# Kernel optimization log

Measured on AMD Instinct MI355X. Metric: run time of the kernel, lower is better.

Reference implementation:

```python
import jax, jax.numpy as jnp
from jax import lax

D_MODEL = 1024
BATCH = 2
SEQ = 8192
DEPTH = 2
DEC_BATCH = 128
DEC_SEQ = 8
PAST_LEN = 8192

RWKV_HEAD = 64
RWKV_HEADS = D_MODEL // RWKV_HEAD
DECAY_LORA = 64
ICL_LORA = 64
GN_EPS = 64e-5
ATT_HEAD_DIM = 64
ATT_HEADS = D_MODEL // ATT_HEAD_DIM
ATT_KV_HEADS = 4
ATT_GROUP = ATT_HEADS // ATT_KV_HEADS
WINDOW = 128
BLOCK = WINDOW
ATT_SCALE = ATT_HEAD_DIM ** -0.5
NEG = -1e30
N_A = (DEPTH + 1) // 2
N_B = DEPTH // 2
ALPHA = (2 * DEPTH) ** 0.25
BETA = (8 * DEPTH) ** -0.25
LN_EPS = 1e-5


def layer_norm(x, g, b):
    xf = x.astype(jnp.float32)
    mu = jnp.mean(xf, -1, keepdims=True)
    var = jnp.mean(jnp.square(xf - mu), -1, keepdims=True)
    return ((xf - mu) * lax.rsqrt(var + LN_EPS) * g.astype(jnp.float32) + b.astype(jnp.float32)).astype(x.dtype)


def rwkv7_mixer(x, shift_prev, wkv0, mu, w_in, w0, w1, w2, a0, a1, a2, k_k, k_a, r_k, gn_g, gn_b, w_out):
    B, T, D = x.shape
    H, N = RWKV_HEADS, RWKV_HEAD
    f32 = jnp.float32
    x_prev = jnp.concatenate([shift_prev[:, None, :].astype(x.dtype), x[:, :-1]], axis=1)
    xx = x_prev - x
    xs = x[None] + xx[None] * mu[:, None, None, :]
    rkvg = jnp.einsum('pbtd,pde->pbte', xs[:4], w_in)
    r, k, v, g = rkvg[0], rkvg[1], rkvg[2], rkvg[3]
    wl = (w0 + jnp.tanh(xs[4] @ w1) @ w2).astype(f32)
    decay = jnp.exp(-jnp.exp(-jax.nn.softplus(-wl) - 0.5))
    a = jax.nn.sigmoid((a0 + (xs[5] @ a1) @ a2).astype(f32))
    heads = lambda t: t.reshape(B, T, H, N)
    kk = heads(k.astype(f32) * k_k.astype(f32))
    kk = kk / jnp.maximum(jnp.sqrt(jnp.sum(kk * kk, -1, keepdims=True)), 1e-12)
    kf = k.astype(f32) * (1.0 + (a - 1.0) * k_a.astype(f32))
    rh, kh, vh, ah, wh = heads(r.astype(f32)), heads(kf), heads(v.astype(f32)), heads(a), heads(decay)
    seq = (jnp.moveaxis(rh, 1, 0), jnp.moveaxis(wh, 1, 0), jnp.moveaxis(kh, 1, 0),
           jnp.moveaxis(vh, 1, 0), jnp.moveaxis(kk, 1, 0), jnp.moveaxis(kk * ah, 1, 0))

    def step(S, inp):
        r_t, w_t, k_t, v_t, kk_t, b_t = inp
        sa = jnp.einsum('bhvk,bhk->bhv', S, kk_t)
        S = S * w_t[:, :, None, :] - sa[..., None] * b_t[:, :, None, :] + v_t[..., None] * k_t[:, :, None, :]
        return S, jnp.einsum('bhvk,bhk->bhv', S, r_t)

    S_fin, ys = lax.scan(step, wkv0.astype(f32), seq)
    y = jnp.moveaxis(ys, 0, 1)
    m = jnp.mean(y, -1, keepdims=True)
    var = jnp.mean(jnp.square(y - m), -1, keepdims=True)
    y = (y - m) * lax.rsqrt(var + GN_EPS) * gn_g.astype(f32).reshape(H, N) + gn_b.astype(f32).reshape(H, N)
    y = y + jnp.sum(rh * kh * r_k.astype(f32), -1, keepdims=True) * vh
    out = (y.reshape(B, T, D).astype(x.dtype) * jax.nn.silu(g)) @ w_out
    return out, x[:, -1], S_fin.astype(x.dtype)


def swa_project(x, w_in):
    B, T, _ = x.shape
    HQ, HKV = ATT_HEADS * ATT_HEAD_DIM, ATT_KV_HEADS * ATT_HEAD_DIM
    z = x @ w_in
    q = z[..., :HQ].reshape(B, T, ATT_KV_HEADS, ATT_GROUP, ATT_HEAD_DIM)
    k = z[..., HQ:HQ + HKV].reshape(B, T, ATT_KV_HEADS, ATT_HEAD_DIM)
    v = z[..., HQ + HKV:HQ + 2 * HKV].reshape(B, T, ATT_KV_HEADS, ATT_HEAD_DIM)
    gate = z[..., HQ + 2 * HKV:]
    return q, k, v, gate


def alibi_slopes():
    h = jnp.arange(1, ATT_HEADS + 1, dtype=jnp.float32)
    return jnp.exp2(-8.0 * h / ATT_HEADS).reshape(ATT_KV_HEADS, ATT_GROUP)


def window_attend(q, k, v, q_pos, k_pos, sinks):
    s = jnp.einsum('bnqhgd,bnshd->bnhgqs', q, k, preferred_element_type=jnp.float32) * ATT_SCALE
    dist = q_pos[:, :, None] - k_pos[:, None, :]
    live = (dist >= 0) & (dist < WINDOW) & (k_pos[:, None, :] >= 0)
    s = s - alibi_slopes()[None, None, :, :, None, None] * dist.astype(jnp.float32)[None, :, None, None]
    s = jnp.where(live[None, :, None, None], s, NEG)
    sink = jnp.broadcast_to(sinks.astype(jnp.float32).reshape(ATT_KV_HEADS, ATT_GROUP)[None, None, :, :, None, None],
                            s.shape[:-1] + (1,))
    p = jax.nn.softmax(jnp.concatenate([s, sink], -1), axis=-1)[..., :-1]
    return jnp.einsum('bnhgqs,bnshd->bnqhgd', p.astype(v.dtype), v)


def swa_prompt(x, w_in, sinks, w_out):
    B, T, _ = x.shape
    nb = T // BLOCK
    q, k, v, gate = swa_project(x, w_in)
    qb = q.reshape(B, nb, BLOCK, ATT_KV_HEADS, ATT_GROUP, ATT_HEAD_DIM)
    kb = k.reshape(B, nb, BLOCK, ATT_KV_HEADS, ATT_HEAD_DIM)
    vb = v.reshape(B, nb, BLOCK, ATT_KV_HEADS, ATT_HEAD_DIM)
    band = lambda t: jnp.concatenate([jnp.concatenate([jnp.zeros_like(t[:, :1]), t[:, :-1]], 1), t], 2)
    pos = jnp.arange(T, dtype=jnp.int32).reshape(nb, BLOCK)
    k_pos = jnp.concatenate([pos - BLOCK, pos], 1)
    o = window_attend(qb, band(kb), band(vb), pos, k_pos, sinks).reshape(B, T, -1)
    out = (o * jax.nn.silu(gate)) @ w_out
    keep = min(WINDOW, T)
    return out, k[:, T - keep:], v[:, T - keep:]


def swa_sample(x, buf_k, buf_v, w_in, sinks, w_out):
    B, T, _ = x.shape
    wb = buf_k.shape[1]
    q, k, v, gate = swa_project(x, w_in)
    keys = jnp.concatenate([buf_k.astype(k.dtype), k], 1)
    vals = jnp.concatenate([buf_v.astype(v.dtype), v], 1)
    q_pos = PAST_LEN + jnp.arange(T, dtype=jnp.int32)
    k_pos = jnp.concatenate([PAST_LEN - wb + jnp.arange(wb, dtype=jnp.int32), q_pos])
    o = window_attend(q[:, None], keys[:, None], vals[:, None], q_pos[None], k_pos[None], sinks)[:, 0]
    out = (o.reshape(B, T, -1) * jax.nn.silu(gate)) @ w_out
    return out, keys[:, T:], vals[:, T:]


def setup_inputs(seed: int = 0) -> dict:
    key = jax.random.key(seed)
    ks = jax.random.split(key, 26)
    f32 = jnp.float32
    D, H, N = D_MODEL, RWKV_HEADS, RWKV_HEAD
    HQ, HKV = ATT_HEADS * ATT_HEAD_DIM, ATT_KV_HEADS * ATT_HEAD_DIM
    wb = min(WINDOW, PAST_LEN)
    nrm = lambda k, shape, s: s * jax.random.normal(k, shape, f32)
    att_cols = jnp.concatenate([jnp.ones((HQ + HKV,), f32), jnp.full((HKV,), BETA, f32), jnp.ones((HQ,), f32)])
    return {
        'x_prompt': nrm(ks[0], (BATCH, SEQ, D), 1.0),
        'x_sample': nrm(ks[1], (DEC_BATCH, DEC_SEQ, D), 1.0),
        'state_wkv': nrm(ks[2], (N_A, DEC_BATCH, H, N, N), 0.3),
        'state_shift': nrm(ks[3], (N_A, DEC_BATCH, D), 1.0),
        'cache_win_k': nrm(ks[4], (N_B, DEC_BATCH, wb, ATT_KV_HEADS, ATT_HEAD_DIM), 1.0),
        'cache_win_v': nrm(ks[5], (N_B, DEC_BATCH, wb, ATT_KV_HEADS, ATT_HEAD_DIM), 1.0),
        'ln_g': 1.0 + nrm(ks[6], (DEPTH, D), 0.05),
        'ln_b': nrm(ks[7], (DEPTH, D), 0.02),
        'rwkv_mu': jax.random.uniform(ks[8], (N_A, 6, D), f32),
        'rwkv_w_in': nrm(ks[9], (N_A, 4, D, D), D ** -0.5) * jnp.array([1.0, 1.0, BETA, 1.0], f32)[None, :, None, None],
        'rwkv_w0': jax.random.uniform(ks[10], (N_A, D), f32, -6.0, 1.0),
        'rwkv_w1': nrm(ks[11], (N_A, D, DECAY_LORA), D ** -0.5),
        'rwkv_w2': nrm(ks[12], (N_A, DECAY_LORA, D), 0.5 * DECAY_LORA ** -0.5),
        'rwkv_a0': nrm(ks[13], (N_A, D), 0.3),
        'rwkv_a1': nrm(ks[14], (N_A, D, ICL_LORA), D ** -0.5),
        'rwkv_a2': nrm(ks[15], (N_A, ICL_LORA, D), 0.5 * ICL_LORA ** -0.5),
        'rwkv_k_k': 0.85 + nrm(ks[16], (N_A, D), 0.05),
        'rwkv_k_a': 1.0 + nrm(ks[17], (N_A, D), 0.05),
        'rwkv_r_k': nrm(ks[18], (N_A, H, N), 0.1),
        'rwkv_gn_g': 1.0 + nrm(ks[19], (N_A, D), 0.05),
        'rwkv_gn_b': nrm(ks[20], (N_A, D), 0.02),
        'rwkv_w_out': nrm(ks[21], (N_A, D, D), BETA * D ** -0.5),
        'att_w_in': nrm(ks[22], (N_B, D, 2 * HQ + 2 * HKV), D ** -0.5) * att_cols,
        'att_sinks': nrm(ks[23], (N_B, ATT_HEADS), 1.0),
        'att_w_out': nrm(ks[24], (N_B, HQ, D), BETA * HQ ** -0.5),
    }


def reference(x_prompt, x_sample, state_wkv, state_shift, cache_win_k, cache_win_v, ln_g, ln_b,
              rwkv_mu, rwkv_w_in, rwkv_w0, rwkv_w1, rwkv_w2, rwkv_a0, rwkv_a1, rwkv_a2, rwkv_k_k,
              rwkv_k_a, rwkv_r_k, rwkv_gn_g, rwkv_gn_b, rwkv_w_out, att_w_in, att_sinks, att_w_out):
    xp, xs = x_prompt, x_sample
    bp = xp.shape[0]
    wkv_p, sh_p, wk_p, wv_p = [], [], [], []
    wkv_s, sh_s, wk_s, wv_s = [], [], [], []
    for i in range(DEPTH):
        j = i // 2
        if i % 2 == 0:
            prm = (rwkv_mu[j], rwkv_w_in[j], rwkv_w0[j], rwkv_w1[j], rwkv_w2[j], rwkv_a0[j], rwkv_a1[j],
                   rwkv_a2[j], rwkv_k_k[j], rwkv_k_a[j], rwkv_r_k[j], rwkv_gn_g[j], rwkv_gn_b[j], rwkv_w_out[j])
            zero_shift = jnp.zeros((bp, D_MODEL), xp.dtype)
            zero_wkv = jnp.zeros((bp, RWKV_HEADS, RWKV_HEAD, RWKV_HEAD), xp.dtype)
            dp, shp, Sp = rwkv7_mixer(xp, zero_shift, zero_wkv, *prm)
            ds, shs, Ss = rwkv7_mixer(xs, state_shift[j], state_wkv[j], *prm)
            wkv_p.append(Sp); sh_p.append(shp); wkv_s.append(Ss); sh_s.append(shs)
        else:
            dp, kp, vp = swa_prompt(xp, att_w_in[j], att_sinks[j], att_w_out[j])
            ds, ksn, vsn = swa_sample(xs, cache_win_k[j], cache_win_v[j], att_w_in[j], att_sinks[j], att_w_out[j])
            wk_p.append(kp); wv_p.append(vp); wk_s.append(ksn); wv_s.append(vsn)
        xp = layer_norm(ALPHA * xp + dp, ln_g[i], ln_b[i])
        xs = layer_norm(ALPHA * xs + ds, ln_g[i], ln_b[i])
    new_wkv_prompt = jnp.stack(wkv_p)
    new_shift_prompt = jnp.stack(sh_p)
    new_win_k_prompt = jnp.stack(wk_p)
    new_win_v_prompt = jnp.stack(wv_p)
    new_wkv_sample = jnp.stack(wkv_s)
    new_shift_sample = jnp.stack(sh_s)
    new_win_k_sample = jnp.stack(wk_s)
    new_win_v_sample = jnp.stack(wv_s)
    return (xp, xs, new_wkv_prompt, new_shift_prompt, new_win_k_prompt, new_win_v_prompt,
            new_wkv_sample, new_shift_sample, new_win_k_sample, new_win_v_sample)
```

## Files before the change

### kernel.hip

```cpp
#include <hip/hip_runtime.h>
#include <hip/hip_cooperative_groups.h>
#include <stdint.h>
#include <cstdio>
namespace cg = cooperative_groups;

#ifndef PHMASK
#define PHMASK 0xFFF
#endif
#ifndef PROBE
#define PROBE 0
#endif
#ifndef REPMASK
#define REPMASK 0
#endif
#ifndef MULTI_LAUNCH
#define MULTI_LAUNCH 0
#endif

typedef unsigned short bf16_t;
typedef _Float16 f16_t;
typedef __attribute__((ext_vector_type(8))) short bf16x8;
typedef __attribute__((ext_vector_type(4))) float f32x4;
typedef __attribute__((ext_vector_type(4))) unsigned u32x4;

#define DM 1024
#define NTOK 17408
#define NPR 16384
#define TP 8192
#define NC 32
#define CL 256
#define NBH 32
#define ALPHA_F 1.41421356237f
#define SMEM_BYTES (61 * 1024)
#define NPHASE 12

#define OUT_Y 0
#define OUT_WKV_P 17825792
#define OUT_SH_P 17956864
#define OUT_WK_P 17958912
#define OUT_WV_P 18024448
#define OUT_WKV_S 18089984
#define OUT_SH_S 26478592
#define OUT_WK_S 26609664
#define OUT_WV_S 30803968

struct Params {
  const float *x_prompt, *x_sample, *state_wkv, *state_shift, *cache_k, *cache_v, *ln_g, *ln_b;
  const float *mu, *w_in, *w0, *w1, *w2, *a0, *a1, *a2, *k_k, *k_a, *r_k, *gn_g, *gn_b, *w_out;
  const float *att_w_in, *att_sinks, *att_w_out;
  float* out;
  unsigned* bar;
  bf16_t *WtIn0, *W2t, *A2t, *WtOut0, *WtIn1, *WtOut1;
  bf16_t *XB, *XXB;
  bf16_t *Rb, *Kb, *Vb, *Gb;
  bf16_t *H1, *H2, *MU16;
  int phase_begin, phase_end;
};

typedef __bf16 hbf2 __attribute__((ext_vector_type(2)));
typedef float f32x2_ __attribute__((ext_vector_type(2)));
__device__ __forceinline__ unsigned pack2(float a, float b) {
  const f32x2_ v = {a, b};
  return __builtin_bit_cast(unsigned, __builtin_convertvector(v, hbf2));
}
__device__ __forceinline__ bf16_t f2bf(float f) { return (bf16_t)(pack2(f, 0.f) & 0xffffu); }
__device__ __forceinline__ float bf2f(bf16_t h) { return __uint_as_float(((unsigned)h) << 16); }
__device__ __forceinline__ float wave_sum(float x) {
#pragma unroll
  for (int o = 32; o >= 1; o >>= 1) x += __shfl_xor(x, o);
  return x;
}
__device__ __forceinline__ float wave_max(float x) {
#pragma unroll
  for (int o = 32; o >= 1; o >>= 1) x = fmaxf(x, __shfl_xor(x, o));
  return x;
}
__device__ __forceinline__ float quad_sum(float x) {
  x += __builtin_bit_cast(float, __builtin_amdgcn_update_dpp(0, __builtin_bit_cast(int, x), 0xB1, 0xF, 0xF, true));
  x += __builtin_bit_cast(float, __builtin_amdgcn_update_dpp(0, __builtin_bit_cast(int, x), 0x4E, 0xF, 0xF, true));
  return x;
}
__device__ __forceinline__ float sigmoidf_(float x) { return __builtin_amdgcn_rcpf(1.f + __expf(-x)); }
__device__ __forceinline__ const float* xin_row(const Params& P, int m) {
  return (m < NPR) ? (P.x_prompt + (size_t)m * DM) : (P.x_sample + (size_t)(m - NPR) * DM);
}

#define XB_TMO      128
#define XB_XCNT(j)  (256  + 64 * (j))
#define XB_XSUB(j)  (1280 + 64 * (j))
#define XB_XGEN(j)  (2304 + 64 * (j))
#define XB_TOP      3328
#define XB_TOPGEN   3392
#define XCD_BAR_WORDS 3456
#define XB_SPIN_CAP (1u << 22)
#define LAS __attribute__((address_space(3)))
__device__ __forceinline__ unsigned xb_ld(unsigned* p) { return __hip_atomic_load(p, __ATOMIC_RELAXED, __HIP_MEMORY_SCOPE_AGENT); }
__device__ __forceinline__ unsigned xb_add(unsigned* p, unsigned v) { return __hip_atomic_fetch_add(p, v, __ATOMIC_RELAXED, __HIP_MEMORY_SCOPE_AGENT); }
__device__ __forceinline__ unsigned xb_xcc_id() { return (unsigned)__builtin_amdgcn_s_getreg((3 << 11) | 20) & 0xFu; }
#define XB_SPIN(cond, bar) do { unsigned _sp = 0; while (cond) { __builtin_amdgcn_s_sleep(1); \
    if ((++_sp & 255u) == 0u) { if (xb_ld(&(bar)[XB_TMO])) break; if (_sp > XB_SPIN_CAP) { atomicAdd(&(bar)[XB_TMO], 1u); break; } } } } while (0)
struct XcdBarrier { unsigned* bar; unsigned x; volatile LAS unsigned* st; };
__device__ __forceinline__ XcdBarrier xcd_barrier_post(unsigned* bar, volatile LAS unsigned* st) {
  XcdBarrier b; b.bar = bar; b.x = xb_xcc_id(); b.st = st;
  if (threadIdx.x == 0) (void)xb_add(&bar[XB_XCNT(b.x)], 1u);
  return b;
}
__device__ __forceinline__ void xcd_barrier_complete(unsigned* bar, unsigned x, unsigned& nloc, unsigned& nx) {
  const unsigned G = gridDim.x * gridDim.y * gridDim.z;
  unsigned sum, cnt, mine, sp = 0u;
  for (;;) {
    sum = 0u; cnt = 0u; mine = 0u;
#pragma unroll
    for (unsigned j = 0; j < 16; ++j) { const unsigned c = xb_ld(&bar[XB_XCNT(j)]); sum += c; cnt += (c > 0u) ? 1u : 0u; mine = (j == x) ? c : mine; }
    if (sum == G) break;
    __builtin_amdgcn_s_sleep(1);
    if ((++sp & 255u) == 0u) { if (xb_ld(&bar[XB_TMO])) break; if (sp > XB_SPIN_CAP) { atomicAdd(&bar[XB_TMO], 1u); break; } }
  }
  nloc = mine > 0u ? mine : 1u; nx = cnt > 0u ? cnt : 1u;
}
__device__ __forceinline__ void xcd_barrier(const XcdBarrier& b) {
  asm volatile("s_waitcnt vmcnt(0)" ::: "memory");
  __syncthreads();
  if (threadIdx.x == 0) {
    unsigned* bar = b.bar;
    __builtin_amdgcn_s_waitcnt(0);
    unsigned nloc = b.st[0], nx = b.st[1];
    if (nloc == 0u) { xcd_barrier_complete(bar, b.x, nloc, nx); b.st[0] = nloc; b.st[1] = nx; }
    const unsigned old = xb_add(&bar[XB_XSUB(b.x)], 1u);
    const unsigned gen = old / nloc;
    if (old + 1u == (gen + 1u) * nloc) {
      __builtin_amdgcn_fence(__ATOMIC_RELEASE, "agent");
      asm volatile("s_waitcnt vmcnt(0)" ::: "memory");
      const unsigned og = xb_add(&bar[XB_TOP], 1u);
      const unsigned tg = og / nx;
      if (og + 1u == (tg + 1u) * nx) xb_add(&bar[XB_TOPGEN], 1u);
      else XB_SPIN(xb_ld(&bar[XB_TOPGEN]) == tg, bar);
      __builtin_amdgcn_fence(__ATOMIC_ACQUIRE, "agent");
      xb_add(&bar[XB_XGEN(b.x)], 1u);
// ... 80 lines not shown
  const int t = threadIdx.x, lane = t & 63, w = t >> 6;
  const int wm = w >> 1, wn = w & 1;
  const int g = lane >> 4, lc = lane & 15;
  const int lr = t >> 2, lc4 = t & 3;
  const int m0 = mt * 128, n0 = nt * 128;

  const bf16_t* Ap; const bf16_t* A2p = nullptr; const bf16_t* mup = nullptr; const bf16_t* Bp; int lda, ldb;
  if (MODE == 1) {
    const int p = (nt < 32) ? (nt >> 3) : (4 + (nt - 32));
    Ap = P.XB; A2p = P.XXB; lda = DM; mup = P.MU16 + (size_t)p * DM;
    Bp = P.WtIn0 + (size_t)((nt < 32) ? n0 : (4096 + (nt - 32) * 128)) * DM; ldb = DM;
  } else if (MODE == 2) {
    Ap = (nt < 8) ? P.H1 : P.H2; lda = 64;
    Bp = ((nt < 8) ? P.W2t : P.A2t) + (size_t)((nt & 7) * 128) * 64; ldb = 64;
  } else if (MODE == 3) { Ap = P.Gb; lda = DM; Bp = P.WtOut0 + (size_t)n0 * DM; ldb = DM; }
  else if (MODE == 4 || MODE == 6) { Ap = P.Rb; lda = DM; Bp = P.WtIn1 + (size_t)n0 * DM; ldb = DM; }
  else { Ap = P.Gb; lda = DM; Bp = P.WtOut1 + (size_t)n0 * DM; ldb = DM; }

  f32x4 acc[4][4];
#pragma unroll
  for (int i = 0; i < 4; i++)
#pragma unroll
    for (int j = 0; j < 4; j++) acc[i][j] = (f32x4){0.f, 0.f, 0.f, 0.f};

  u32x4 ra[2][2][2], rb[2][2][2], ra2[2][2][2], rmu[2][2];
  const unsigned voffA = (unsigned)(lr * lda + lc4 * 8) * 2u;
  const unsigned voffB = (unsigned)(lr * ldb + lc4 * 8) * 2u;
  const char* baseA = (const char*)(Ap + (size_t)m0 * lda);
  const char* baseA2 = (const char*)(A2p + (size_t)m0 * lda);
  const char* baseB = (const char*)Bp;
#define LOADH(S_, kt_, H_) do { if ((kt_) < KT) { \
    _Pragma("unroll") for (int ii_ = 0; ii_ < 2; ii_++) { \
      const size_t uo_ = ((size_t)(64 * ii_) * lda + (size_t)(kt_) * 64 + 32 * (H_)) * 2; \
      const size_t uob_ = ((size_t)(64 * ii_) * ldb + (size_t)(kt_) * 64 + 32 * (H_)) * 2; \
      ra[S_][H_][ii_] = *(const u32x4*)(baseA + uo_ + voffA); \
      if (MODE == 1) ra2[S_][H_][ii_] = *(const u32x4*)(baseA2 + uo_ + voffA); \
      rb[S_][H_][ii_] = *(const u32x4*)(baseB + uob_ + voffB); \
    } \
    if (MODE == 1) rmu[S_][H_] = *(const u32x4*)(mup + (kt_) * 64 + 32 * (H_) + lc4 * 8); \
  } } while (0)
#define STOREH(S_, H_, B_) do { \
    _Pragma("unroll") for (int ii_ = 0; ii_ < 2; ii_++) { \
      const int row_ = lr + 64 * ii_; \
      u32x4 av_ = ra[S_][H_][ii_]; \
      if (MODE == 1) { \
        const u32x4 xv_ = ra[S_][H_][ii_], dv_ = ra2[S_][H_][ii_], mv_ = rmu[S_][H_]; \
        av_ = (u32x4){xs16(xv_.x, dv_.x, mv_.x), xs16(xv_.y, dv_.y, mv_.y), xs16(xv_.z, dv_.z, mv_.z), xs16(xv_.w, dv_.w, mv_.w)}; \
      } \
      *(u32x4*)(Asb[B_] + row_ * LDB + lc4 * 8) = av_; \
      *(u32x4*)(Bsb[B_] + row_ * LDB + lc4 * 8) = rb[S_][H_][ii_]; \
    } \
  } while (0)
#define COMPUTE_SUB(B_) do { if (!(MODE == 6 && PROBE == 3)) { \
    bf16x8 af[4], bfr[4]; \
    _Pragma("unroll") for (int i = 0; i < 4; i++) af[i] = *(const bf16x8*)(Bsb[B_] + (wn * 64 + i * 16 + lc) * LDB + g * 8); \
    _Pragma("unroll") for (int j = 0; j < 4; j++) bfr[j] = *(const bf16x8*)(Asb[B_] + (wm * 64 + j * 16 + lc) * LDB + g * 8); \
    _Pragma("unroll") for (int i = 0; i < 4; i++) \
      _Pragma("unroll") for (int j = 0; j < 4; j++) { \
        if (MODE == 1) acc[i][j] = __builtin_amdgcn_mfma_f32_16x16x32_f16(__builtin_bit_cast(f16x8, af[i]), __builtin_bit_cast(f16x8, bfr[j]), acc[i][j], 0, 0, 0); \
        else acc[i][j] = __builtin_amdgcn_mfma_f32_16x16x32_bf16(af[i], bfr[j], acc[i][j], 0, 0, 0); \
      } \
  } } while (0)
  __syncthreads();
  LOADH(0, 0, 0); LOADH(0, 0, 1); LOADH(1, 1, 0); LOADH(1, 1, 1);
  STOREH(0, 0, 0);
  LOADH(0, 2, 0);
  __syncthreads();
  for (int kt = 0; kt < KT; kt += 2) {
    STOREH(0, 1, 1); LOADH(0, kt + 2, 1);
    COMPUTE_SUB(0);
    if (!(MODE == 6 && PROBE == 5)) __syncthreads();
    if (kt + 1 < KT) { STOREH(1, 0, 0); LOADH(1, kt + 3, 0); }
    COMPUTE_SUB(1);
    __syncthreads();
    if (kt + 1 < KT) {
      STOREH(1, 1, 1); LOADH(1, kt + 3, 1);
      COMPUTE_SUB(0);
      if (!(MODE == 6 && PROBE == 5)) __syncthreads();
      if (kt + 2 < KT) { STOREH(0, 0, 0); LOADH(0, kt + 4, 0); }
      COMPUTE_SUB(1);
      __syncthreads();
    }
  }
#pragma unroll
  for (int i = 0; i < 4; i++) {
    const int nl = wn * 64 + i * 16 + 4 * g;
#pragma unroll
    for (int j = 0; j < 4; j++) {
      const int m = m0 + wm * 64 + j * 16 + lc;
      const f32x4 v = acc[i][j];
      if (MODE == 1) {
        if (nt < 32) {
          const int p = nt >> 3, c = (nt & 7) * 128 + nl;
          bf16_t* dst = (p == 0) ? P.Rb : (p == 1) ? P.Kb : (p == 2) ? P.Vb : P.Gb;
          uint2 o; o.x = pack2(v[0], v[1]); o.y = pack2(v[2], v[3]);
          *(uint2*)(dst + (size_t)m * DM + c) = o;
        } else if (nl < 64) {
          uint2 o;
          if (nt == 32) { o.x = pack2(tanhf(v[0]), tanhf(v[1])); o.y = pack2(tanhf(v[2]), tanhf(v[3])); *(uint2*)(P.H1 + (size_t)m * 64 + nl) = o; }
          else { o.x = pack2(v[0], v[1]); o.y = pack2(v[2], v[3]); *(uint2*)(P.H2 + (size_t)m * 64 + nl) = o; }
        }
      } else if (MODE == 2) {
        const int c = (nt & 7) * 128 + nl;
        f16_t o[4];
        if (nt < 8) {
          const float4 w0v = *(const float4*)(P.w0 + c);
          const float ws[4] = {w0v.x, w0v.y, w0v.z, w0v.w};
#pragma unroll
          for (int r = 0; r < 4; r++) o[r] = (f16_t)(sigmoidf_(ws[r] + v[r]) * 0.60653065971f);
          *(uint2*)(((f16_t*)(P.out + OUT_Y)) + (size_t)m * DM + c) = *(uint2*)o;
        } else {
          const float4 a0v = *(const float4*)(P.a0 + c);
          const float as_[4] = {a0v.x, a0v.y, a0v.z, a0v.w};
#pragma unroll
          for (int r = 0; r < 4; r++) o[r] = (f16_t)sigmoidf_(as_[r] + v[r]);
          *(uint2*)(((f16_t*)(P.out + OUT_Y) + (size_t)NTOK * DM) + (size_t)m * DM + c) = *(uint2*)o;
        }
      } else if (MODE == 3 || MODE == 5) {
        const int c = n0 + nl;
        float4 res;
        if (MODE == 3) res = *(const float4*)(xin_row(P, m) + c);
        else res = *(const float4*)(P.out + OUT_Y + (size_t)m * DM + c);
        float4 o = make_float4(v[0] + ALPHA_F * res.x, v[1] + ALPHA_F * res.y, v[2] + ALPHA_F * res.z, v[3] + ALPHA_F * res.w);
        *(float4*)(P.out + OUT_Y + (size_t)m * DM + c) = o;
      } else if (MODE == 6) {
        uint2 o; o.x = pack2(v[0], v[1]); o.y = pack2(v[2], v[3]);
        *(uint2*)(P.XB + (size_t)(m & 4095) * DM + ((n0 + nl) & 1023)) = o;
      } else if (MODE == 4) {
        uint2 o; o.x = pack2(v[0], v[1]); o.y = pack2(v[2], v[3]);
        if (nt < 8) { *(uint2*)(P.Kb + (size_t)m * DM + n0 + nl) = o; }
        else if (nt >= 12) { *(uint2*)(P.Vb + (size_t)m * DM + (nt - 12) * 128 + nl) = o; }
        else {
          const bool isk = nt < 10;
          const int ck = (nt & 1) * 128 + nl;
          bf16_t* K1 = P.XB; bf16_t* V1 = P.XB + (size_t)NTOK * 256; bf16_t* VT1 = P.XB + (size_t)NTOK * 512;
          *(uint2*)((isk ? K1 : V1) + (size_t)m * 256 + ck) = o;
          const float4 fo = make_float4(v[0], v[1], v[2], v[3]);
          if (m < NPR) {
            const int b = m >> 13, tt = m & (TP - 1);
            if (!isk) {
              const int hk = ck >> 6, d = ck & 63;
              bf16_t* vt = VT1 + ((size_t)((b * 4 + hk) * 64 + d)) * TP + tt;
              vt[0] = f2bf(v[0]); vt[TP] = f2bf(v[1]); vt[2 * TP] = f2bf(v[2]); vt[3 * TP] = f2bf(v[3]);
            }
            if (tt >= TP - 128) *(float4*)(P.out + (isk ? OUT_WK_P : OUT_WV_P) + ((size_t)(b * 128 + tt - (TP - 128))) * 256 + ck) = fo;
          } else {
            const int ms = m - NPR, b = ms >> 3, tt = ms & 7;
            *(float4*)(P.out + (isk ? OUT_WK_S : OUT_WV_S) + ((size_t)(b * 128 + 120 + tt)) * 256 + ck) = fo;
          }
        }
      }
    }
  }
}
__device__ __forceinline__ void gemm1_part(const Params& P, unsigned char* smem, int part, int first, int stride) {
  const int nnt = part ? 16 : 18;
  for (int tile = first; tile < 136 * nnt; tile += stride) {
    const int mt = tile % 136, ntl = tile / 136;
    const int nt = part ? ((ntl < 8) ? ntl : (24 + ntl - 8)) : ((ntl < 16) ? (8 + ntl) : (32 + ntl - 16));
    gemm_tile<1>(P, smem, mt, nt);
  }
}
template <int MODE>
__device__ __forceinline__ void gemm_phase(const Params& P, unsigned char* smem, int bid, int nb) {
  constexpr int NT = (MODE == 1) ? 34 : (MODE == 2) ? 16 : (MODE == 4 || MODE == 6) ? 20 : 8;
  const int ntiles = 136 * NT;
  for (int tile = bid; tile < ntiles; tile += nb) gemm_tile<MODE>(P, smem, tile % 136, tile / 136);
}

#define TS 8
#define REC 392
typedef float f32x2 __attribute__((ext_vector_type(2)));
__device__ __forceinline__ f32x2 pkfma(f32x2 a, f32x2 b, f32x2 c) { return __builtin_elementwise_fma(a, b, c); }
#define DPP_ADD(x, ctrl) ((x) + __builtin_bit_cast(float, __builtin_amdgcn_update_dpp(0, __builtin_bit_cast(int, (x)), (ctrl), 0xF, 0xF, true)))
__device__ __forceinline__ float wave_sum_fast(float x) {
  x = DPP_ADD(x, 0xB1); x = DPP_ADD(x, 0x4E); x = DPP_ADD(x, 0x141); x = DPP_ADD(x, 0x140);
  const int xi = __builtin_bit_cast(int, x);
  const float t0 = __builtin_bit_cast(float, __builtin_amdgcn_readlane(xi, 0)), t1 = __builtin_bit_cast(float, __builtin_amdgcn_readlane(xi, 16));
  const float t2 = __builtin_bit_cast(float, __builtin_amdgcn_readlane(xi, 32)), t3 = __builtin_bit_cast(float, __builtin_amdgcn_readlane(xi, 48));
  return (t0 + t1) + (t2 + t3);
}
#define LD8(dst, ptr) do { _Pragma("unroll") for (int j4_ = 0; j4_ < 4; j4_++) { const f32x4 v_ = *(const f32x4*)((ptr) + 4 * j4_); \
    dst[2 * j4_] = (f32x2){v_[0], v_[1]}; dst[2 * j4_ + 1] = (f32x2){v_[2], v_[3]}; } } while (0)

template <int INIT  , bool USEV, bool WRITEY>
__device__ __forceinline__ void scan_unit(const Params& P, float* ws, int lane, int tok0, int nsteps, int h, const float* init_ptr, float* fin) {
  const int rq = lane >> 2, q = lane & 3;
  f32x2 s[4][8];
#pragma unroll
  for (int i = 0; i < 4; i++)
#pragma unroll
    for (int j = 0; j < 8; j++) {
      if (INIT == 1) s[i][j] = (f32x2){((rq + 16 * i) == (16 * q + 2 * j)) ? 1.f : 0.f, ((rq + 16 * i) == (16 * q + 2 * j + 1)) ? 1.f : 0.f};
      else s[i][j] = (f32x2){0.f, 0.f};
    }
  if (INIT == 2) {
#pragma unroll
    for (int i = 0; i < 4; i++) LD8(s[i], init_ptr + (size_t)(rq + 16 * i) * 64 + 16 * q);
  }
  const int c = h * 64 + lane;
  const float kkc = P.k_k[c], kac = P.k_a[c], rkc = P.r_k[c];
  const int crow = h * 64 + rq + 16 * q;
  const float gng = P.gn_g[crow], gnb = P.gn_b[crow];
  const f16_t* EW = ((const f16_t*)(P.out + OUT_Y));
  const f16_t* AA = ((const f16_t*)(P.out + OUT_Y) + (size_t)NTOK * DM);

  bf16_t rk[TS], rv[TS], rr[TS]; f16_t ra_[TS], re_[TS];
#define LOAD_RAW(tb) do { _Pragma("unroll") for (int tt_ = 0; tt_ < TS; tt_++) { const size_t off_ = (size_t)(tok0 + (tb) + tt_) * DM + c; \
    rk[tt_] = P.Kb[off_]; ra_[tt_] = AA[off_]; re_[tt_] = EW[off_]; if (USEV) rv[tt_] = P.Vb[off_]; if (WRITEY) rr[tt_] = P.Rb[off_]; } } while (0)
  LOAD_RAW(0);
  for (int t0 = 0; t0 < nsteps; t0 += TS) {
    {
      float gcum = 1.f;
#pragma unroll
      for (int tt = 0; tt < TS; tt++) {
        const float kraw = bf2f(rk[tt]);
        const float a = (float)ra_[tt];
        const float wd = __expf(-(float)re_[tt]);
        float kkv = kraw * kkc;
        const float ss = wave_sum_fast(kkv * kkv);
        kkv = kkv * __builtin_amdgcn_rsqf(fmaxf(ss, 1e-24f));
        const float kf = kraw * (1.f + (a - 1.f) * kac);
        float* rec = ws + tt * REC;
        rec[lane] = kkv * gcum;
        gcum *= wd;
        const float ginv = __builtin_amdgcn_rcpf(gcum);
        rec[128 + lane] = kf * ginv; rec[192 + lane] = kkv * a * ginv;
        if (WRITEY) {
          const float r = bf2f(rr[tt]);
          rec[256 + lane] = r * gcum;
          const float bonus = wave_sum_fast(r * kf * rkc);
          if (lane == 0) rec[384] = bonus;
        }
        if (USEV) rec[320 + lane] = bf2f(rv[tt]);
      }
      ws[TS * REC + lane] = gcum;
    }
    __builtin_amdgcn_wave_barrier();
    asm volatile("s_waitcnt lgkmcnt(0)" ::: "memory");
    if (t0 + TS < nsteps) LOAD_RAW(t0 + TS);
#pragma unroll 1
    for (int tt = 0; tt < TS; tt++) {
      const float* rec = ws + tt * REC;
      f32x2 o2[8];
      LD8(o2, rec + 16 * q);
      f32x2 nsa2[4];
      {
        f32x2 acc[4];
#pragma unroll
        for (int i = 0; i < 4; i++) acc[i] = s[i][0] * o2[0];
#pragma unroll
        for (int j = 1; j < 8; j++)
#pragma unroll
          for (int i = 0; i < 4; i++) acc[i] = pkfma(s[i][j], o2[j], acc[i]);
#pragma unroll
        for (int i = 0; i < 4; i++) { const float t = -quad_sum(acc[i][0] + acc[i][1]); nsa2[i] = (f32x2){t, t}; }
      }
      float vv[4];
      if (USEV) {
#pragma unroll
        for (int i = 0; i < 4; i++) vv[i] = rec[320 + rq + 16 * i];
      }
      f32x2 b2[8];
      LD8(b2, rec + 192 + 16 * q);
      if (USEV) LD8(o2, rec + 128 + 16 * q);
#pragma unroll
      for (int i = 0; i < 4; i++) {
#pragma unroll
        for (int j = 0; j < 8; j++) s[i][j] = pkfma(nsa2[i], b2[j], s[i][j]);
        if (USEV) {
          const f32x2 vv2 = (f32x2){vv[i], vv[i]};
#pragma unroll
          for (int j = 0; j < 8; j++) s[i][j] = pkfma(vv2, o2[j], s[i][j]);
        }
      }
      if (WRITEY) {
        LD8(o2, rec + 256 + 16 * q);
        float y[4];
        {
          f32x2 acc[4];
#pragma unroll
          for (int i = 0; i < 4; i++) acc[i] = s[i][0] * o2[0];
#pragma unroll
          for (int j = 1; j < 8; j++)
#pragma unroll
            for (int i = 0; i < 4; i++) acc[i] = pkfma(s[i][j], o2[j], acc[i]);
#pragma unroll
          for (int i = 0; i < 4; i++) y[i] = quad_sum(acc[i][0] + acc[i][1]);
        }
        const float ysel = (q == 0) ? y[0] : (q == 1) ? y[1] : (q == 2) ? y[2] : y[3];
        const float vsel = (q == 0) ? vv[0] : (q == 1) ? vv[1] : (q == 2) ? vv[2] : vv[3];
        const float mean = wave_sum_fast(ysel) * (1.f / 64.f);
        const float ex2 = wave_sum_fast(ysel * ysel) * (1.f / 64.f);
        const float var = fmaxf(ex2 - mean * mean, 0.f);
        float yo = (ysel - mean) * rsqrtf(var + 64e-5f) * gng + gnb + rec[384] * vsel;
        const size_t off = (size_t)(tok0 + t0 + tt) * DM + crow;
        const float gt = bf2f(P.Gb[off]);
        yo *= gt * sigmoidf_(gt);
        P.Gb[off] = f2bf(yo);
      }
    }
    {
      f32x2 ge[8];
      LD8(ge, ws + TS * REC + 16 * q);
#pragma unroll
      for (int i = 0; i < 4; i++)
#pragma unroll
        for (int j = 0; j < 8; j++) s[i][j] *= ge[j];
    }
    __builtin_amdgcn_wave_barrier();
    asm volatile("s_waitcnt lgkmcnt(0)" ::: "memory");
  }
  if (fin) {
#pragma unroll
    for (int i = 0; i < 4; i++)
#pragma unroll
      for (int j4 = 0; j4 < 4; j4++)
        *(f32x4*)(fin + (size_t)(rq + 16 * i) * 64 + 16 * q + 4 * j4) = (f32x4){s[i][2 * j4][0], s[i][2 * j4][1], s[i][2 * j4 + 1][0], s[i][2 * j4 + 1][1]};
  }
}

__device__ __forceinline__ void phase_scan1(const Params& P, unsigned char* smem, int bid, int nb) {
  const int lane = threadIdx.x & 63, w = threadIdx.x >> 6;
  float* ws = (float*)smem + w * (TS * REC + 64);
  float* Ploc = P.out + OUT_WK_S;
  float* Sloc = P.out + OUT_WV_S;
  const int hb = nb >> 1;
  if (bid >= hb) { gemm1_part(P, smem, 1, bid - hb, nb - hb); return; }
  for (int u = w * hb + bid; u < NBH * (NC - 1) * 2; u += 4 * hb) {
    const int kind = (u ^ (u / (4 * hb))) & 1, rest = u >> 1;
    const int c = rest % (NC - 1), bh = rest / (NC - 1);
    const int tok0 = (bh >> 4) * TP + c * CL, h = bh & 15;
    float* fin = (kind ? Ploc : Sloc) + (size_t)(bh * (NC - 1) + c) * 4096;
    if (kind) scan_unit<1, false, false>(P, ws, lane, tok0, CL, h, nullptr, fin);
    else scan_unit<0, true, false>(P, ws, lane, tok0, CL, h, nullptr, fin);
  }
}
__device__ __forceinline__ void phase_scan2(const Params& P, unsigned char* smem, int bid, int nb) {
  const int lane = threadIdx.x & 63, w = threadIdx.x >> 6;
  float* ws = (float*)smem + w * 256;
  float* Ploc = P.out + OUT_WK_S;
  float* Sloc = P.out + OUT_WV_S;
  for (int item = bid; item < NBH * 4; item += nb) {
    const int bh = item >> 2, row0 = (item & 3) * 16 + w * 4;
    float s[4];
    {
      const float* S0 = Sloc + (size_t)(bh * (NC - 1)) * 4096;
#pragma unroll
      for (int r = 0; r < 4; r++) s[r] = S0[(row0 + r) * 64 + lane];
    }
    for (int c = 1; c < NC - 1; c++) {
      const float* Pc = Ploc + (size_t)(bh * (NC - 1) + c) * 4096;
      float* Sc = Sloc + (size_t)(bh * (NC - 1) + c) * 4096;
      float acc[4];
#pragma unroll
      for (int r = 0; r < 4; r++) { acc[r] = Sc[(row0 + r) * 64 + lane]; ws[r * 64 + lane] = s[r]; }
      __builtin_amdgcn_wave_barrier();
      asm volatile("s_waitcnt lgkmcnt(0)" ::: "memory");
#pragma unroll 1
      for (int hf = 0; hf < 2; hf++) {
        float p[32];
#pragma unroll
        for (int i = 0; i < 32; i++) p[i] = Pc[(hf * 32 + i) * 64 + lane];
#pragma unroll
        for (int r = 0; r < 4; r++) {
#pragma unroll
          for (int i4 = 0; i4 < 8; i4++) {
            const float4 sv = *(const float4*)(ws + r * 64 + hf * 32 + 4 * i4);
            acc[r] = fmaf(sv.x, p[4 * i4], acc[r]); acc[r] = fmaf(sv.y, p[4 * i4 + 1], acc[r]);
            acc[r] = fmaf(sv.z, p[4 * i4 + 2], acc[r]); acc[r] = fmaf(sv.w, p[4 * i4 + 3], acc[r]);
          }
        }
      }
      __builtin_amdgcn_wave_barrier();
      asm volatile("s_waitcnt lgkmcnt(0)" ::: "memory");
#pragma unroll
      for (int r = 0; r < 4; r++) { s[r] = acc[r]; Sc[(row0 + r) * 64 + lane] = acc[r]; }
    }
  }
}
__device__ __forceinline__ void phase_scan3(const Params& P, unsigned char* smem, int bid, int nb) {
  const int lane = threadIdx.x & 63, w = threadIdx.x >> 6;
  float* ws = (float*)smem + w * (TS * REC + 64);
  float* Sloc = P.out + OUT_WV_S;
  const int hb = nb >> 1;
  if (bid < hb) {
    for (int u = w * hb + bid; u < NBH * NC; u += 4 * hb) {
      const int bh = u >> 5, c = u & 31;
      const int tok0 = (bh >> 4) * TP + c * CL, h = bh & 15;
      const float* ip = (c > 0) ? (Sloc + (size_t)(bh * (NC - 1) + c - 1) * 4096) : nullptr;
      float* fin = (c == NC - 1) ? (P.out + OUT_WKV_P + (size_t)bh * 4096) : nullptr;
      if (c > 0) scan_unit<2, true, true>(P, ws, lane, tok0, CL, h, ip, fin);
      else scan_unit<0, true, true>(P, ws, lane, tok0, CL, h, ip, fin);
    }
  } else {
    for (int sb = w * (nb - hb) + (bid - hb); sb < 2048; sb += 4 * (nb - hb))
      scan_unit<2, true, true>(P, ws, lane, NPR + (sb >> 4) * 8, 8, sb & 15, P.state_wkv + (size_t)sb * 4096, P.out + OUT_WKV_S + (size_t)sb * 4096);
  }
}

__device__ __forceinline__ void phase_ln(const Params& P, int layer, int bid, int nb) {
  const int lane = threadIdx.x & 63, w = threadIdx.x >> 6;
  const float* gg = P.ln_g + layer * DM; const float* bb = P.ln_b + layer * DM;
  for (int tok = bid * 4 + w; tok < NTOK; tok += nb * 4) {
    f32x4* row = (f32x4*)(P.out + OUT_Y + (size_t)tok * DM);
    f32x4 v[4];
    float sum = 0.f;
#pragma unroll
    for (int i = 0; i < 4; i++) { v[i] = row[lane + 64 * i]; sum += v[i][0] + v[i][1] + v[i][2] + v[i][3]; }
    const float mean = wave_sum(sum) * (1.f / 1024.f);
    float sq = 0.f;
#pragma unroll
    for (int i = 0; i < 4; i++) { v[i] -= mean; sq += v[i][0] * v[i][0] + v[i][1] * v[i][1] + v[i][2] * v[i][2] + v[i][3] * v[i][3]; }
    const float rs = rsqrtf(wave_sum(sq) * (1.f / 1024.f) + 1e-5f);
#pragma unroll
    for (int i = 0; i < 4; i++) {
      const f32x4 g4 = ((const f32x4*)gg)[lane + 64 * i], b4 = ((const f32x4*)bb)[lane + 64 * i];
      const f32x4 o = v[i] * rs * g4 + b4;
      row[lane + 64 * i] = o;
      if (layer == 0) { uint2 ob; ob.x = pack2(o[0], o[1]); ob.y = pack2(o[2], o[3]); ((uint2*)(P.Rb + (size_t)tok * DM))[lane + 64 * i] = ob; }
    }
  }
}

__device__ __forceinline__ void attn_prompt_item(const Params& P, unsigned char* smem, int item) {
  const int qh = item & 1, hk = (item >> 1) & 3, n = (item >> 3) & 63, b = item >> 9;
  bf16_t* Ks = (bf16_t*)smem;
  bf16_t* Vs = Ks + 192 * 72;
  const bf16_t* K1 = P.XB; const bf16_t* VT1 = P.XB + (size_t)NTOK * 512;
  const bf16_t* Q1 = P.Kb; const bf16_t* G1 = P.Vb; bf16_t* AO = P.Gb;
  const int t = threadIdx.x, lane = t & 63, w = t >> 6;
  const int g = lane >> 4, lc = lane & 15;
  const int pos0 = (n - 1) * 128 + 64 * qh;
  __syncthreads();
#pragma unroll
  for (int i = 0; i < 6; i++) {
    const int idx = t + 256 * i; const int row = idx >> 3, ch = idx & 7; const int pos = pos0 + row;
    uint4 v = make_uint4(0, 0, 0, 0);
    if (pos >= 0) v = *(const uint4*)(K1 + ((size_t)(b * TP + pos)) * 256 + hk * 64 + ch * 8);
    *(uint4*)(Ks + row * 72 + ch * 8) = v;
  }
#pragma unroll
  for (int i = 0; i < 6; i++) {
    const int idx = t + 256 * i; const int d = idx / 24, ch = idx % 24; const int pos = pos0 + ch * 8;
    uint4 v = make_uint4(0, 0, 0, 0);
    if (pos >= 0) v = *(const uint4*)(VT1 + ((size_t)((b * 4 + hk) * 64 + d)) * TP + pos);
    *(uint4*)(Vs + d * 200 + ch * 8) = v;
  }
  __syncthreads();
  const int h = hk * 4 + w;
  const float slope = exp2f(-0.5f * (float)(h + 1));
  const float sink = P.att_sinks[h];
  for (int sb = 0; sb < 2; sb++) {
    const int i0 = 64 * qh + 32 * sb;
    const int tokb = b * TP + n * 128 + i0;
    bf16x8 qf[2][2];
#pragma unroll
    for (int nn = 0; nn < 2; nn++)
#pragma unroll
      for (int ks = 0; ks < 2; ks++) qf[nn][ks] = *(const bf16x8*)(Q1 + (size_t)(tokb + 16 * nn + lc) * DM + h * 64 + ks * 32 + g * 8);
    float mrun[2] = {sink, sink}, lrun[2] = {1.f, 1.f};
    f32x4 O[4][2];
#pragma unroll
    for (int dm = 0; dm < 4; dm++) { O[dm][0] = (f32x4){0.f, 0.f, 0.f, 0.f}; O[dm][1] = (f32x4){0.f, 0.f, 0.f, 0.f}; }
    for (int kt = 0; kt < 3; kt++) {
      if (n == 0 && (qh + kt) < 2) continue;
      f32x4 S[4][2];
#pragma unroll
      for (int mm = 0; mm < 4; mm++) { S[mm][0] = (f32x4){0.f, 0.f, 0.f, 0.f}; S[mm][1] = (f32x4){0.f, 0.f, 0.f, 0.f}; }
#pragma unroll
      for (int ks = 0; ks < 2; ks++)
#pragma unroll
        for (int mm = 0; mm < 4; mm++) {
          const bf16x8 kf = *(const bf16x8*)(Ks + (kt * 64 + mm * 16 + lc) * 72 + ks * 32 + g * 8);
          S[mm][0] = __builtin_amdgcn_mfma_f32_16x16x32_bf16(kf, qf[0][ks], S[mm][0], 0, 0, 0);
          S[mm][1] = __builtin_amdgcn_mfma_f32_16x16x32_bf16(kf, qf[1][ks], S[mm][1], 0, 0, 0);
        }
#pragma unroll
      for (int nn = 0; nn < 2; nn++) {
        const int qi = i0 + 16 * nn + lc;
        float mx = mrun[nn];
#pragma unroll
        for (int mm = 0; mm < 4; mm++)
#pragma unroll
          for (int r = 0; r < 4; r++) {
// ... 176 lines not shown

__global__ void __launch_bounds__(256, 2) fwd_kernel(Params P) {
  __shared__ __attribute__((aligned(16))) unsigned char smem[SMEM_BYTES];
  const int bid = blockIdx.x, nb = gridDim.x;
#if !MULTI_LAUNCH
  __shared__ uint4 xb_words;
  if (threadIdx.x == 0) xb_words = make_uint4(0u, 0u, 0u, 0u);
  __syncthreads();
  XcdBarrier xb = xcd_barrier_post(P.bar, (volatile LAS unsigned*)&xb_words);
#endif
#if (PHMASK >> 0) & 1
  RUN_PH(0, phase_prep(P, smem, bid, nb));
#endif
#if (PHMASK >> 1) & 1
  RUN_PH(1, gemm1_part(P, smem, 0, bid, nb));
#endif
#if (PHMASK >> 2) & 1
  RUN_PH(2, gemm_phase<2>(P, smem, bid, nb));
#endif
#if (PHMASK >> 3) & 1
  RUN_PH(3, phase_scan1(P, smem, bid, nb));
#endif
#if (PHMASK >> 4) & 1
  RUN_PH(4, phase_scan2(P, smem, bid, nb));
#endif
#if (PHMASK >> 5) & 1
  RUN_PH(5, phase_scan3(P, smem, bid, nb));
#endif
#if (PHMASK >> 6) & 1
  RUN_PH(6, gemm_phase<3>(P, smem, bid, nb));
#endif
#if (PHMASK >> 7) & 1
  RUN_PH(7, phase_ln(P, 0, bid, nb));
#endif
#if (PHMASK >> 8) & 1
  RUN_PH(8, gemm_phase<4>(P, smem, bid, nb));
#endif
#if (PHMASK >> 9) & 1
  RUN_PH(9, phase_attn(P, smem, bid, nb));
#endif
#if (PHMASK >> 10) & 1
  RUN_PH(10, gemm_phase<5>(P, smem, bid, nb));
#endif
#if (PHMASK >> 11) & 1
  RUN_PH(11, phase_ln(P, 1, bid, nb));
#endif
#if PROBE && PROBE < 7
  xcd_barrier(xb);
  gemm_phase<6>(P, smem, bid, nb);
#endif
#if !MULTI_LAUNCH
  if (P.phase_end > NPHASE) cg::this_grid().sync();
#endif
}

extern "C" void kernel_launch(void* const* d_in, const int* in_sizes, int n_in, void* d_out, int out_size, void* d_ws, size_t ws_size, hipStream_t stream) {
  Params P{};
  P.x_prompt = (const float*)d_in[0]; P.x_sample = (const float*)d_in[1]; P.state_wkv = (const float*)d_in[2]; P.state_shift = (const float*)d_in[3];
  P.cache_k = (const float*)d_in[4]; P.cache_v = (const float*)d_in[5]; P.ln_g = (const float*)d_in[6]; P.ln_b = (const float*)d_in[7];
  P.mu = (const float*)d_in[8]; P.w_in = (const float*)d_in[9]; P.w0 = (const float*)d_in[10]; P.w1 = (const float*)d_in[11]; P.w2 = (const float*)d_in[12];
  P.a0 = (const float*)d_in[13]; P.a1 = (const float*)d_in[14]; P.a2 = (const float*)d_in[15]; P.k_k = (const float*)d_in[16]; P.k_a = (const float*)d_in[17];
  P.r_k = (const float*)d_in[18]; P.gn_g = (const float*)d_in[19]; P.gn_b = (const float*)d_in[20]; P.w_out = (const float*)d_in[21];
  P.att_w_in = (const float*)d_in[22]; P.att_sinks = (const float*)d_in[23]; P.att_w_out = (const float*)d_in[24];
  P.out = (float*)d_out;
  unsigned char* ws = (unsigned char*)d_ws;
  size_t off = 0;
  auto take = [&](size_t bytes) { unsigned char* p = ws + off; off += (bytes + 255) & ~(size_t)255; return p; };
  P.bar = (unsigned*)take(16384);
  P.WtIn0 = (bf16_t*)take((size_t)4352 * DM * 2);
  P.W2t = (bf16_t*)take((size_t)DM * 64 * 2);
  P.A2t = (bf16_t*)take((size_t)DM * 64 * 2);
  P.WtOut0 = (bf16_t*)take((size_t)DM * DM * 2);
  P.WtIn1 = (bf16_t*)take((size_t)2560 * DM * 2);
  P.WtOut1 = (bf16_t*)take((size_t)DM * DM * 2);
  P.XB = (bf16_t*)take((size_t)NTOK * DM * 2);
  P.XXB = (bf16_t*)take((size_t)NTOK * DM * 2);
  P.Rb = (bf16_t*)take((size_t)NTOK * DM * 2);
  P.Kb = (bf16_t*)take((size_t)NTOK * DM * 2);
  P.Vb = (bf16_t*)take((size_t)NTOK * DM * 2);
  P.Gb = (bf16_t*)take((size_t)NTOK * DM * 2);
  P.H1 = (bf16_t*)take((size_t)NTOK * 64 * 2);
  P.H2 = (bf16_t*)take((size_t)NTOK * 64 * 2);
  P.MU16 = (bf16_t*)take((size_t)6 * DM * 2);
  if (off > ws_size) { fprintf(stderr, "workspace too small: need %zu have %zu\n", off, ws_size); return; }
#if MULTI_LAUNCH
  for (int ph = 0; ph < NPHASE; ph++) {
    P.phase_begin = ph; P.phase_end = ph + 1;
    hipLaunchKernelGGL(fwd_kernel, dim3(512), dim3(256), 0, stream, P);
  }
#else
  static int grid_blocks = 0;
  if (!grid_blocks) {
    int dev = 0, cus = 0, per_cu = 0;
    hipGetDevice(&dev);
    hipDeviceGetAttribute(&cus, hipDeviceAttributeMultiprocessorCount, dev);
    hipOccupancyMaxActiveBlocksPerMultiprocessor(&per_cu, fwd_kernel, 256, 0);
    if (per_cu > 2) per_cu = 2;
    if (per_cu < 1) per_cu = 1;
    grid_blocks = cus * per_cu;
  }
  hipMemsetAsync(P.bar, 0, 16384, stream);
  P.phase_begin = 0; P.phase_end = NPHASE;
  void* args[] = {&P};
  hipError_t e = hipLaunchCooperativeKernel((void*)fwd_kernel, dim3(grid_blocks), dim3(256), args, 0, stream);
  if (e != hipSuccess) fprintf(stderr, "cooperative launch failed: %s (grid %d)\n", hipGetErrorString(e), grid_blocks);
#endif
}
```

Baseline: 1.450 ms.

## Precompute per-head k_k norms in projection GEMM epilogue for RWKV scan

Moves the per-token, per-head L2 normalization of kk out of the sequential scan: the input-projection GEMM epilogue computes the inverse norm from the bf16-rounded K tile and writes it to a new workspace buffer. The scan then reads one float per token and head instead of doing a wave-wide reduction on its serial critical path. It also hoists the LDS loads of the scan records earlier, makes the wave index uniform via readfirstlane, and simplifies address math in the raw loads. This adds an extra global buffer and a few epilogue shuffles in the GEMM.

```diff
diff --git a/kernel.hip b/kernel.hip
--- a/kernel.hip
+++ b/kernel.hip
@@ -54,6 +54,7 @@
   bf16_t *XB, *XXB;
   bf16_t *Rb, *Kb, *Vb, *Gb;
   bf16_t *H1, *H2, *MU16;
+  float* INVN;
   int phase_begin, phase_end;
 };
 
@@ -300,6 +301,25 @@
       __syncthreads();
     }
   }
+  if (MODE == 1 && nt >= 8 && nt < 16) {
+    const int hh = (nt & 7) * 2 + wn;
+    float kkw[4][4];
+#pragma unroll
+    for (int i = 0; i < 4; i++) { const float4 kq = *(const float4*)(P.k_k + hh * 64 + i * 16 + 4 * g); kkw[i][0] = kq.x; kkw[i][1] = kq.y; kkw[i][2] = kq.z; kkw[i][3] = kq.w; }
+#pragma unroll
+    for (int j = 0; j < 4; j++) {
+      float ssq = 0.f;
+#pragma unroll
+      for (int i = 0; i < 4; i++) {
+        const unsigned u0 = pack2(acc[i][j][0], acc[i][j][1]), u1 = pack2(acc[i][j][2], acc[i][j][3]);
+        const float q0 = __uint_as_float(u0 << 16) * kkw[i][0], q1 = __uint_as_float(u0 & 0xffff0000u) * kkw[i][1];
+        const float q2 = __uint_as_float(u1 << 16) * kkw[i][2], q3 = __uint_as_float(u1 & 0xffff0000u) * kkw[i][3];
+        ssq = fmaf(q0, q0, ssq); ssq = fmaf(q1, q1, ssq); ssq = fmaf(q2, q2, ssq); ssq = fmaf(q3, q3, ssq);
+      }
+      ssq += __shfl_xor(ssq, 16); ssq += __shfl_xor(ssq, 32);
+      if (g == 0) P.INVN[(size_t)(m0 + wm * 64 + j * 16 + lc) * 16 + hh] = __builtin_amdgcn_rsqf(fmaxf(ssq, 1e-24f));
+    }
+  }
 #pragma unroll
   for (int i = 0; i < 4; i++) {
     const int nl = wn * 64 + i * 16 + 4 * g;
@@ -423,9 +443,11 @@
   const f16_t* EW = ((const f16_t*)(P.out + OUT_Y));
   const f16_t* AA = ((const f16_t*)(P.out + OUT_Y) + (size_t)NTOK * DM);
 
-  bf16_t rk[TS], rv[TS], rr[TS]; f16_t ra_[TS], re_[TS];
-#define LOAD_RAW(tb) do { _Pragma("unroll") for (int tt_ = 0; tt_ < TS; tt_++) { const size_t off_ = (size_t)(tok0 + (tb) + tt_) * DM + c; \
-    rk[tt_] = P.Kb[off_]; ra_[tt_] = AA[off_]; re_[tt_] = EW[off_]; if (USEV) rv[tt_] = P.Vb[off_]; if (WRITEY) rr[tt_] = P.Rb[off_]; } } while (0)
+  bf16_t rk[TS], rv[TS], rr[TS]; f16_t ra_[TS], re_[TS]; float rn_[TS];
+#define LOAD_RAW(tb) do { const size_t ub_ = (size_t)(tok0 + (tb)) * DM; \
+    const bf16_t* kb_ = P.Kb + ub_; const f16_t* ab_ = AA + ub_; const f16_t* eb_ = EW + ub_; const bf16_t* vb_ = P.Vb + ub_; const bf16_t* rb_ = P.Rb + ub_; \
+    _Pragma("unroll") for (int tt_ = 0; tt_ < TS; tt_++) { const unsigned off_ = (unsigned)(tt_ * DM + c); \
+    rn_[tt_] = P.INVN[(size_t)(tok0 + (tb) + tt_) * 16 + h]; rk[tt_] = kb_[off_]; ra_[tt_] = ab_[off_]; re_[tt_] = eb_[off_]; if (USEV) rv[tt_] = vb_[off_]; if (WRITEY) rr[tt_] = rb_[off_]; } } while (0)
   LOAD_RAW(0);
   for (int t0 = 0; t0 < nsteps; t0 += TS) {
     {
@@ -435,9 +457,7 @@
         const float kraw = bf2f(rk[tt]);
         const float a = (float)ra_[tt];
         const float wd = __expf(-(float)re_[tt]);
-        float kkv = kraw * kkc;
-        const float ss = wave_sum_fast(kkv * kkv);
-        kkv = kkv * __builtin_amdgcn_rsqf(fmaxf(ss, 1e-24f));
+        const float kkv = kraw * kkc * rn_[tt];
         const float kf = kraw * (1.f + (a - 1.f) * kac);
         float* rec = ws + tt * REC;
         rec[lane] = kkv * gcum;
@@ -460,8 +480,10 @@
 #pragma unroll 1
     for (int tt = 0; tt < TS; tt++) {
       const float* rec = ws + tt * REC;
-      f32x2 o2[8];
+      f32x2 o2[8], b2[8], kf2[8];
       LD8(o2, rec + 16 * q);
+      LD8(b2, rec + 192 + 16 * q);
+      if (USEV) LD8(kf2, rec + 128 + 16 * q);
       f32x2 nsa2[4];
       {
         f32x2 acc[4];
@@ -479,9 +501,7 @@
 #pragma unroll
         for (int i = 0; i < 4; i++) vv[i] = rec[320 + rq + 16 * i];
       }
-      f32x2 b2[8];
-      LD8(b2, rec + 192 + 16 * q);
-      if (USEV) LD8(o2, rec + 128 + 16 * q);
+      if (WRITEY) LD8(o2, rec + 256 + 16 * q);
 #pragma unroll
       for (int i = 0; i < 4; i++) {
 #pragma unroll
@@ -489,11 +509,10 @@
         if (USEV) {
           const f32x2 vv2 = (f32x2){vv[i], vv[i]};
 #pragma unroll
-          for (int j = 0; j < 8; j++) s[i][j] = pkfma(vv2, o2[j], s[i][j]);
+          for (int j = 0; j < 8; j++) s[i][j] = pkfma(vv2, kf2[j], s[i][j]);
         }
       }
       if (WRITEY) {
-        LD8(o2, rec + 256 + 16 * q);
         float y[4];
         {
           f32x2 acc[4];
@@ -539,7 +558,7 @@
 }
 
 __device__ __forceinline__ void phase_scan1(const Params& P, unsigned char* smem, int bid, int nb) {
-  const int lane = threadIdx.x & 63, w = threadIdx.x >> 6;
+  const int lane = threadIdx.x & 63, w = __builtin_amdgcn_readfirstlane((int)(threadIdx.x >> 6));
   float* ws = (float*)smem + w * (TS * REC + 64);
   float* Ploc = P.out + OUT_WK_S;
   float* Sloc = P.out + OUT_WV_S;
@@ -555,7 +574,7 @@
   }
 }
 __device__ __forceinline__ void phase_scan2(const Params& P, unsigned char* smem, int bid, int nb) {
-  const int lane = threadIdx.x & 63, w = threadIdx.x >> 6;
+  const int lane = threadIdx.x & 63, w = __builtin_amdgcn_readfirstlane((int)(threadIdx.x >> 6));
   float* ws = (float*)smem + w * 256;
   float* Ploc = P.out + OUT_WK_S;
   float* Sloc = P.out + OUT_WV_S;
@@ -598,7 +617,7 @@
   }
 }
 __device__ __forceinline__ void phase_scan3(const Params& P, unsigned char* smem, int bid, int nb) {
-  const int lane = threadIdx.x & 63, w = threadIdx.x >> 6;
+  const int lane = threadIdx.x & 63, w = __builtin_amdgcn_readfirstlane((int)(threadIdx.x >> 6));
   float* ws = (float*)smem + w * (TS * REC + 64);
   float* Sloc = P.out + OUT_WV_S;
   const int hb = nb >> 1;
@@ -618,7 +637,7 @@
 }
 
 __device__ __forceinline__ void phase_ln(const Params& P, int layer, int bid, int nb) {
-  const int lane = threadIdx.x & 63, w = threadIdx.x >> 6;
+  const int lane = threadIdx.x & 63, w = __builtin_amdgcn_readfirstlane((int)(threadIdx.x >> 6));
   const float* gg = P.ln_g + layer * DM; const float* bb = P.ln_b + layer * DM;
   for (int tok = bid * 4 + w; tok < NTOK; tok += nb * 4) {
     f32x4* row = (f32x4*)(P.out + OUT_Y + (size_t)tok * DM);
@@ -961,6 +980,7 @@
   P.H1 = (bf16_t*)take((size_t)NTOK * 64 * 2);
   P.H2 = (bf16_t*)take((size_t)NTOK * 64 * 2);
   P.MU16 = (bf16_t*)take((size_t)6 * DM * 2);
+  P.INVN = (float*)take((size_t)NTOK * 16 * 4);
   if (off > ws_size) { fprintf(stderr, "workspace too small: need %zu have %zu\n", off, ws_size); return; }
 #if MULTI_LAUNCH
   for (int ph = 0; ph < NPHASE; ph++) {
```

Result: faster. 1.404 ms (-3.1%).
